# Performance work log

Hardware: AMD Instinct MI355X
Metric: run time of the kernel (lower is better)

The kernel has to match this reference:

```python
"""One inference step of a hybrid diffusion / flow-matching backbone (2 layers), shared weights.

Layer pattern (DEPTH layers, single mixer sub-layer each, adaLN-modulated pre-RMSNorm, gated residual):
  even layers: [multi-scale pooling mixer A (4 channel groups, windows 2/4/8/16) || 2-D neighbourhood
               attention B (8 heads, 8x16 clamped grid window + learned 2-D relative bias, plus all
               context keys in one softmax)], one combined input projection, one output projection.
  odd layers:  [short gated conv mixer C (width-3 depthwise) || Conformer conv module D (GLU, width-31
               depthwise, LayerNorm, swish)], one combined input projection, one output projection.
  Every branch carries a SiLU gate path of its own width (Mamba-block widening) instead of an FFN.
  Context tokens are an un-noised prefix: same weights, modulated by c_ctx, read only context tokens.

Inputs:
  x_prompt (BATCH, SEQ, D_MODEL)            context tokens of new requests (group i)
  x_sample (DEC_BATCH, DEC_SEQ, D_MODEL)    noisy latent tokens on a (DEC_SEQ//GRID_W, GRID_W) grid (group ii)
  cache_k, cache_v (DEC_BATCH, N_EVEN, N_HEADS_B, PAST_LEN, HEAD_DIM_B)  cached context keys/values
  c (DEC_BATCH, D_MODEL) conditioning vectors; c_ctx (D_MODEL,) learned context modulation vector
  followed by the weights.
Outputs (tuple):
  y_prompt  (BATCH, SEQ, D_MODEL)
  y_sample  (DEC_BATCH, DEC_SEQ, D_MODEL)
  new_cache_k (BATCH, N_EVEN, N_HEADS_B, SEQ, HEAD_DIM_B)
  new_cache_v (BATCH, N_EVEN, N_HEADS_B, SEQ, HEAD_DIM_B)
"""
import jax, jax.numpy as jnp
from jax import lax

D_MODEL = 1024
BATCH = 16
SEQ = 256
DEPTH = 2
DEC_BATCH = 2
DEC_SEQ = 1024
PAST_LEN = 256

GRID_W = 64
W_A = D_MODEL // 2
N_POOL_GROUPS = 4
POOL_GROUP = W_A // N_POOL_GROUPS
POOL_HALF = (1, 2, 4, 8)
N_HEADS_B = 8
HEAD_DIM_B = (D_MODEL // 2) // N_HEADS_B
W_B = N_HEADS_B * HEAD_DIM_B
WIN_H = 8
WIN_W = 16
W_C = D_MODEL // 2
W_D = D_MODEL // 2
CONV_C = 3
CONV_D = 31
N_EVEN = (DEPTH + 1) // 2
N_ODD = DEPTH // 2
IN_EVEN = 2 * W_A + 4 * W_B
IN_ODD = 4 * W_C + 3 * W_D
EPS = 1e-6


def rmsnorm(x, g):
    xf = x.astype(jnp.float32)
    y = xf * lax.rsqrt(jnp.mean(xf * xf, axis=-1, keepdims=True) + EPS)
    return (y * g.astype(jnp.float32)).astype(x.dtype)


def layernorm(x, g, b):
    xf = x.astype(jnp.float32)
    mu = jnp.mean(xf, axis=-1, keepdims=True)
    var = jnp.mean(jnp.square(xf - mu), axis=-1, keepdims=True)
    y = (xf - mu) * lax.rsqrt(var + EPS)
    return (y * g.astype(jnp.float32) + b.astype(jnp.float32)).astype(x.dtype)


def modulated_norm(x, cond, norm_g, w_mod, b_mod):
    m = jax.nn.silu(cond) @ w_mod + b_mod
    shift, scale, gate = jnp.split(m, 3, axis=-1)
    return rmsnorm(x, norm_g) * (1 + scale) + shift, gate


def depthwise_conv(x, w, width):
    return lax.conv_general_dilated(x, w[:, None, :], window_strides=(1,),
                                    padding=[(width // 2, width // 2)],
                                    dimension_numbers=('NWC', 'WIO', 'NWC'),
                                    feature_group_count=x.shape[-1])


def pool_mixer(u, w_pool, pool_scale):
    bsz, t, _ = u.shape
    uf = u.astype(jnp.float32).reshape(bsz, t, N_POOL_GROUPS, POOL_GROUP)
    cs = jnp.concatenate([jnp.zeros((bsz, 1, N_POOL_GROUPS, POOL_GROUP), jnp.float32),
                          jnp.cumsum(uf, axis=1)], axis=1)
    pos = jnp.arange(t)[:, None]
    half = jnp.array(POOL_HALF, dtype=jnp.int32)[None, :]
    lo = jnp.clip(pos - half, 0, t)
    hi = jnp.clip(pos + half, 0, t)
    gidx = jnp.arange(N_POOL_GROUPS)[None, :]
    win_sum = cs[:, hi, gidx] - cs[:, lo, gidx]
    mean = win_sum / (hi - lo).astype(jnp.float32)[None, :, :, None]
    p = (mean - uf).astype(u.dtype)
    y = jnp.einsum('btgc,gcd->btgd', p, w_pool).reshape(bsz, t, W_A)
    return y * pool_scale


def context_attention(q, k, v):
    bsz, l = q.shape[:2]
    s = jnp.einsum('bqhd,bkhd->bhqk', q, k).astype(jnp.float32) * (HEAD_DIM_B ** -0.5)
    p = jax.nn.softmax(s, axis=-1).astype(v.dtype)
    return jnp.einsum('bhqk,bkhd->bqhd', p, v).reshape(bsz, l, W_B)


def neighbourhood_attention(q, k, v, kc, vc, rpb):
    bsz, t = q.shape[:2]
    rows = t // GRID_W
    kh = min(WIN_H, rows)
    kw = min(WIN_W, GRID_W)
    qg = q.reshape(bsz, rows, GRID_W, N_HEADS_B, HEAD_DIM_B)
    kg = k.reshape(bsz, rows, GRID_W, N_HEADS_B, HEAD_DIM_B)
    vg = v.reshape(bsz, rows, GRID_W, N_HEADS_B, HEAD_DIM_B)
    r = jnp.arange(rows)
    row_idx = jnp.clip(r - kh // 2, 0, rows - kh)[:, None] + jnp.arange(kh)[None, :]
    k_band = kg[:, row_idx]
    v_band = vg[:, row_idx]
    col = jnp.arange(GRID_W)
    col_start = jnp.clip(col - kw // 2, 0, GRID_W - kw)
    col_ok = (col[None, :] >= col_start[:, None]) & (col[None, :] < col_start[:, None] + kw)
    dr = row_idx - r[:, None] + (WIN_H - 1)
    dc = jnp.clip(col[None, :] - col[:, None], -(WIN_W - 1), WIN_W - 1) + (WIN_W - 1)
    bias = rpb[:, dr[:, None, :, None], dc[None, :, None, :]].astype(jnp.float32)
    scale = HEAD_DIM_B ** -0.5
    s_loc = jnp.einsum('brqhd,brkwhd->bhrqkw', qg, k_band).astype(jnp.float32) * scale + bias
    s_loc = jnp.where(col_ok[:, None, :], s_loc, -jnp.inf)
    s_ctx = jnp.einsum('brqhd,bhld->bhrql', qg, kc).astype(jnp.float32) * scale
    n_loc = kh * GRID_W
    s = jnp.concatenate([s_loc.reshape(bsz, N_HEADS_B, rows, GRID_W, n_loc), s_ctx], axis=-1)
    p = jax.nn.softmax(s, axis=-1).astype(v.dtype)
    p_loc = p[..., :n_loc].reshape(bsz, N_HEADS_B, rows, GRID_W, kh, GRID_W)
    p_ctx = p[..., n_loc:]
    o = (jnp.einsum('bhrqkw,brkwhd->brqhd', p_loc, v_band)
         + jnp.einsum('bhrql,bhld->brqhd', p_ctx, vc))
    return o.reshape(bsz, t, W_B)


def even_layer(x, cond, ctx_kv, norm_g, w_mod, b_mod, w_in, w_pool, pool_scale, rpb, w_out):
    bsz, t, _ = x.shape
    h, gate = modulated_norm(x, cond, norm_g, w_mod, b_mod)
    proj = h @ w_in
    u_a, g_a, q, k, v, g_b = jnp.split(
        proj, [W_A, 2 * W_A, 2 * W_A + W_B, 2 * W_A + 2 * W_B, 2 * W_A + 3 * W_B], axis=-1)
    q = q.reshape(bsz, t, N_HEADS_B, HEAD_DIM_B)
    k = k.reshape(bsz, t, N_HEADS_B, HEAD_DIM_B)
    v = v.reshape(bsz, t, N_HEADS_B, HEAD_DIM_B)
    a_out = pool_mixer(u_a, w_pool, pool_scale) * jax.nn.silu(g_a)
    if ctx_kv is None:
        att = context_attention(q, k, v)
        kv = (k.transpose(0, 2, 1, 3), v.transpose(0, 2, 1, 3))
    else:
        att = neighbourhood_attention(q, k, v, ctx_kv[0], ctx_kv[1], rpb)
        kv = None
    b_out = att * jax.nn.silu(g_b)
    y = jnp.concatenate([a_out, b_out], axis=-1) @ w_out
    return x + gate * y, kv


def odd_layer(x, cond, norm_g, w_mod, b_mod, w_in, conv_c, conv_d, conv_d_b, ln_g, ln_b, w_out):
    h, gate = modulated_norm(x, cond, norm_g, w_mod, b_mod)
    proj = h @ w_in
    b_c, c_c, x_c, g_c, a_d, b_d, g_d = jnp.split(
        proj, [W_C, 2 * W_C, 3 * W_C, 4 * W_C, 4 * W_C + W_D, 4 * W_C + 2 * W_D], axis=-1)
    c_out = b_c * depthwise_conv(c_c * x_c, conv_c, CONV_C) * jax.nn.silu(g_c)
    z = depthwise_conv(a_d * jax.nn.sigmoid(b_d), conv_d, CONV_D) + conv_d_b
    z = jax.nn.silu(layernorm(z, ln_g, ln_b))
    d_out = z * jax.nn.silu(g_d)
    y = jnp.concatenate([c_out, d_out], axis=-1) @ w_out
    return x + gate * y


def setup_inputs(seed: int = 0) -> dict:
    key = jax.random.key(seed)
    ks = jax.random.split(key, 24)
    nrm = lambda k, s: jax.random.normal(k, s, jnp.float32)
    D = D_MODEL
    return {
        "x_prompt": nrm(ks[0], (BATCH, SEQ, D)),
        "x_sample": nrm(ks[1], (DEC_BATCH, DEC_SEQ, D)),
        "cache_k": nrm(ks[2], (DEC_BATCH, N_EVEN, N_HEADS_B, PAST_LEN, HEAD_DIM_B)),
        "cache_v": nrm(ks[3], (DEC_BATCH, N_EVEN, N_HEADS_B, PAST_LEN, HEAD_DIM_B)),
        "c": nrm(ks[4], (DEC_BATCH, D)),
        "c_ctx": nrm(ks[5], (D,)),
        "norm_g": 1.0 + 0.02 * nrm(ks[6], (DEPTH, D)),
        "w_mod": 0.5 * D ** -0.5 * nrm(ks[7], (DEPTH, D, 3 * D)),
        "b_mod": 0.02 * nrm(ks[8], (DEPTH, 3 * D)),
        "w_in_even": D ** -0.5 * nrm(ks[9], (N_EVEN, D, IN_EVEN)),
        "w_pool": POOL_GROUP ** -0.5 * nrm(ks[10], (N_EVEN, N_POOL_GROUPS, POOL_GROUP, POOL_GROUP)),
        "pool_scale": 1.0 + 0.1 * nrm(ks[11], (N_EVEN, W_A)),
        "rpb": 0.1 * nrm(ks[12], (N_EVEN, N_HEADS_B, 2 * WIN_H - 1, 2 * WIN_W - 1)),
        "w_out_even": (W_A + W_B) ** -0.5 * nrm(ks[13], (N_EVEN, W_A + W_B, D)),
        "w_in_odd": D ** -0.5 * nrm(ks[14], (N_ODD, D, IN_ODD)),
        "conv_c": CONV_C ** -0.5 * nrm(ks[15], (N_ODD, CONV_C, W_C)),
        "conv_d": CONV_D ** -0.5 * nrm(ks[16], (N_ODD, CONV_D, W_D)),
        "conv_d_b": 0.02 * nrm(ks[17], (N_ODD, W_D)),
        "ln_g": 1.0 + 0.02 * nrm(ks[18], (N_ODD, W_D)),
        "ln_b": 0.02 * nrm(ks[19], (N_ODD, W_D)),
        "w_out_odd": (W_C + W_D) ** -0.5 * nrm(ks[20], (N_ODD, W_C + W_D, D)),
        "final_g": 1.0 + 0.02 * nrm(ks[21], (D,)),
    }


def reference(x_prompt, x_sample, cache_k, cache_v, c, c_ctx, norm_g, w_mod, b_mod,
              w_in_even, w_pool, pool_scale, rpb, w_out_even, w_in_odd, conv_c, conv_d,
              conv_d_b, ln_g, ln_b, w_out_odd, final_g):
    cond_ctx = c_ctx[None, None, :]
    cond_lat = c[:, None, :]
    xp, xs = x_prompt, x_sample
    new_k, new_v = [], []
    for layer in range(DEPTH):
        i = layer // 2
        common = (norm_g[layer], w_mod[layer], b_mod[layer])
        if layer % 2 == 0:
            ew = (w_in_even[i], w_pool[i], pool_scale[i], rpb[i], w_out_even[i])
            xp, kv = even_layer(xp, cond_ctx, None, *common, *ew)
            new_k.append(kv[0])
            new_v.append(kv[1])
            xs, _ = even_layer(xs, cond_lat, (cache_k[:, i], cache_v[:, i]), *common, *ew)
        else:
            ow = (w_in_odd[i], conv_c[i], conv_d[i], conv_d_b[i], ln_g[i], ln_b[i], w_out_odd[i])
            xp = odd_layer(xp, cond_ctx, *common, *ow)
            xs = odd_layer(xs, cond_lat, *common, *ow)
    y_prompt = rmsnorm(xp, final_g)
    y_sample = rmsnorm(xs, final_g)
    new_cache_k = jnp.stack(new_k, axis=1)
    new_cache_v = jnp.stack(new_v, axis=1)
    return (y_prompt, y_sample, new_cache_k, new_cache_v)
```

## Files before the change

### kernel.hip

```cpp
#include <hip/hip_runtime.h>
#include <hip/hip_cooperative_groups.h>
#include <cstdio>
namespace cg = cooperative_groups;

#define PROBE_REPEAT 0x00
#define PROBE_SYNC2 0
#ifndef MULTI_LAUNCH
#define MULTI_LAUNCH 0
#endif

typedef unsigned short u16;
using bf16x8 = __attribute__((ext_vector_type(8))) short;
using f32x4 = __attribute__((ext_vector_type(4))) float;
using u32x4 = __attribute__((ext_vector_type(4))) unsigned;
using u32x2 = __attribute__((ext_vector_type(2))) unsigned;

constexpr int D = 1024;
constexpr int NP = 4096;
constexpr int NS = 2048;
constexpr int NTOK = NP + NS;
constexpr int IN_E = 3072;
constexpr int IN_O = 3584;
constexpr int NTHR = 256;
constexpr int SMEM_BYTES = 64 * 1024;
// ... 28 lines not shown
__device__ __forceinline__ float wave_sum(float v) {
#pragma unroll
  for (int o = 32; o >= 1; o >>= 1) v += __shfl_xor(v, o);
  return v;
}
__device__ __forceinline__ int cond_of_token(int tok) { return tok < NP ? 0 : 1 + ((tok - NP) >> 10); }

__device__ void mod_unit(const P& p, int u, float* sm) {
  const int layer = u / 96, cg32 = u % 96;
  const int tid = threadIdx.x;
  float* sc = sm;
  float* red = sm + 3 * 1024;
  __syncthreads();
#pragma unroll
  for (int q = 0; q < 12; ++q) {
    const int i = tid + q * NTHR;
    const int cv = i >> 10, k = i & 1023;
    const float v = (cv == 0) ? p.c_ctx[k] : p.c[(cv - 1) * 1024 + k];
    sc[i] = silu_f(v);
  }
  __syncthreads();
  const int cq = tid & 7, ks = tid >> 3;
  const float* W = p.w_mod + (size_t)layer * 1024 * 3072 + cg32 * 32 + cq * 4;
  float a[3][4] = {};
#pragma unroll 8
  for (int i = 0; i < 32; ++i) {
    int k = ks * 32 + i;
    using nf4 = __attribute__((ext_vector_type(4))) float;
    const nf4 wq = __builtin_nontemporal_load(reinterpret_cast<const nf4*>(W + (size_t)k * 3072));
    float4 w = make_float4(wq.x, wq.y, wq.z, wq.w);
#pragma unroll
    for (int cv = 0; cv < 3; ++cv) {
      float s = sc[cv * 1024 + k];
      a[cv][0] += s * w.x; a[cv][1] += s * w.y; a[cv][2] += s * w.z; a[cv][3] += s * w.w;
    }
  }
#pragma unroll
  for (int cv = 0; cv < 3; ++cv)
#pragma unroll
    for (int j = 0; j < 4; ++j) {
      float v = a[cv][j];
      v += __shfl_xor(v, 8); v += __shfl_xor(v, 16); v += __shfl_xor(v, 32);
      a[cv][j] = v;
    }
  const int lane = tid & 63, wid = tid >> 6;
  if (lane < 8) {
#pragma unroll
    for (int cv = 0; cv < 3; ++cv)
#pragma unroll
      for (int j = 0; j < 4; ++j) red[wid * 96 + cv * 32 + lane * 4 + j] = a[cv][j];
  }
  __syncthreads();
  if (tid < 96) {
    int cv = tid >> 5, col = tid & 31;
    float v = red[tid] + red[96 + tid] + red[192 + tid] + red[288 + tid];
    int n = cg32 * 32 + col;
    v += p.b_mod[layer * 3072 + n];
    p.mod[(layer * 3 + cv) * 3072 + n] = v;
  }
}

__device__ __forceinline__ int perm_row_general(int s) {
  const int tile = s >> 7, c = s & 127, wc = c >> 6, q = c & 63;
  const int n = ((q >> 5) << 1) | ((q >> 2) & 1), i = (((q >> 3) & 3) << 2) | (q & 3);
  return tile * 128 + wc * 64 + n * 16 + i;
}
__device__ __forceinline__ int perm_row_odd(int s) {
  if (s >= 3072) return perm_row_general(s);
  const int region = s >> 9, ch = s & 511;
  const int type = (region == 0 || region == 3) ? 0 : (region <= 2 ? 1 : 2);
  const int member = (region == 0 || region == 1 || region == 4) ? 0 : 1;
  const int chunk = ch >> 6, wc = (ch >> 5) & 1, cw = ch & 31;
  const int n = member * 2 + ((cw >> 2) & 1), i = ((cw >> 3) << 2) | (cw & 3);
  return (type * 8 + chunk) * 128 + wc * 64 + n * 16 + i;
}
template <int MODE>
__device__ void transpose_tile(const float* __restrict__ src, u16* __restrict__ dst, int K, int N, int t, float* sm) {
  const int tid = threadIdx.x;
  const int ntn = N >> 6;
  const int k0 = (t / ntn) * 64, n0 = (t % ntn) * 64;
  __syncthreads();
  {
    const int r = tid >> 4, c4 = tid & 15;
#pragma unroll
    for (int i = 0; i < 4; ++i) {
      int k = r + 16 * i;
      using nf4 = __attribute__((ext_vector_type(4))) float;
      const nf4 vq = __builtin_nontemporal_load(reinterpret_cast<const nf4*>(src + (size_t)(k0 + k) * N + n0 + c4 * 4));
      float4 v = make_float4(vq.x, vq.y, vq.z, vq.w);
      float* d = sm + k * 65 + c4 * 4;
      d[0] = v.x; d[1] = v.y; d[2] = v.z; d[3] = v.w;
    }
  }
  __syncthreads();
  {
    const int kc = tid & 7, nl = tid >> 3;
#pragma unroll
    for (int i = 0; i < 2; ++i) {
      int n = nl + 32 * i;
      float v[8];
#pragma unroll
      for (int j = 0; j < 8; ++j) v[j] = sm[(kc * 8 + j) * 65 + n];
      u32x4 o;
      o.x = pack2(v[0], v[1]); o.y = pack2(v[2], v[3]); o.z = pack2(v[4], v[5]); o.w = pack2(v[6], v[7]);
      const int drow = MODE == 0 ? (n0 + n) : (MODE == 1 ? perm_row_general(n0 + n) : perm_row_odd(n0 + n));
      *reinterpret_cast<u32x4*>(dst + (size_t)drow * K + k0 + kc * 8) = o;
    }
  }
}

__device__ void phase0(const P& p, char* smem) {
  float* sm = reinterpret_cast<float*>(smem);
  constexpr int T0 = 192, T1 = T0 + 768, T2 = T1 + 256, T3 = T2 + 896, T4 = T3 + 256, T5 = T4 + 16;
  for (int u = blockIdx.x; u < T5; u += gridDim.x) {
    if (u < T0) mod_unit(p, u, sm);
    else if (u < T1) transpose_tile<1>(p.w_in_even, p.wt_in_even, 1024, 3072, u - T0, sm);
    else if (u < T2) transpose_tile<1>(p.w_out_even, p.wt_out_even, 1024, 1024, u - T1, sm);
    else if (u < T3) transpose_tile<2>(p.w_in_odd, p.wt_in_odd, 1024, 3584, u - T2, sm);
    else if (u < T4) transpose_tile<1>(p.w_out_odd, p.wt_out_odd, 1024, 1024, u - T3, sm);
    else { int t = u - T4; int g = t >> 2; transpose_tile<0>(p.w_pool + g * 16384, p.wpt + g * 16384, 128, 128, t & 3, sm); }
  }
}

__device__ void phase_norm(const P& p, int layer, const float* xa, const float* xb) {
  const int lane = threadIdx.x & 63, wid = threadIdx.x >> 6;
  if (layer == 0) {
    for (int prow = blockIdx.x * 4 + wid; prow < IN_O; prow += gridDim.x * 4) {
      const u16* wrow = p.wt_in_odd + (size_t)prow * D + lane * 16;
      const u32x4 w0 = *reinterpret_cast<const u32x4*>(wrow), w1 = *reinterpret_cast<const u32x4*>(wrow + 8);
      const float wf[16] = {bflo(w0.x), bfhi(w0.x), bflo(w0.y), bfhi(w0.y), bflo(w0.z), bfhi(w0.z), bflo(w0.w), bfhi(w0.w),
                            bflo(w1.x), bfhi(w1.x), bflo(w1.y), bfhi(w1.y), bflo(w1.z), bfhi(w1.z), bflo(w1.w), bfhi(w1.w)};
#pragma unroll
      for (int cv = 0; cv < 3; ++cv) {
        const float* sh = p.mod + (size_t)(3 + cv) * 3072 + lane * 16;
        float a = 0.f;
#pragma unroll
        for (int q = 0; q < 4; ++q) {
          const float4 s4 = *reinterpret_cast<const float4*>(sh + q * 4);
          a += s4.x * wf[q * 4] + s4.y * wf[q * 4 + 1] + s4.z * wf[q * 4 + 2] + s4.w * wf[q * 4 + 3];
        }
        a = wave_sum(a);
        if (lane == 0) p.bias1[cv * IN_O + prow] = a;
      }
    }
    for (int i = blockIdx.x * NTHR + threadIdx.x; i < 2 * 32768; i += gridDim.x * NTHR) {
      const float* src = (i < 32768 ? p.cache_k : p.cache_v) + (size_t)(i & 32767) * 8;
      u16* dst = (i < 32768 ? p.kcb : p.vcb) + (size_t)(i & 32767) * 8;
      const float4 a = *reinterpret_cast<const float4*>(src), c = *reinterpret_cast<const float4*>(src + 4);
      u32x4 o; o.x = pack2(a.x, a.y); o.y = pack2(a.z, a.w); o.z = pack2(c.x, c.y); o.w = pack2(c.z, c.w);
      *reinterpret_cast<u32x4*>(dst) = o;
    }
  }
  const float* g = p.norm_g + layer * 1024;
  for (int tok = blockIdx.x * 4 + wid; tok < NTOK; tok += gridDim.x * 4) {
    const float* x = tok < NP ? xa + (size_t)tok * D : xb + (size_t)(tok - NP) * D;
    const float* m = p.mod + (size_t)(layer * 3 + cond_of_token(tok)) * 3072;
    float4 v[4], ggv[4], shv[4], scv[4];
    float ss = 0.f;
#pragma unroll
    for (int i = 0; i < 4; ++i) {
      const int k = i * 256 + lane * 4;
      v[i] = *reinterpret_cast<const float4*>(x + k);
      ggv[i] = *reinterpret_cast<const float4*>(g + k);
      shv[i] = *reinterpret_cast<const float4*>(m + k);
      scv[i] = *reinterpret_cast<const float4*>(m + 1024 + k);
    }
#pragma unroll
    for (int i = 0; i < 4; ++i) ss += v[i].x * v[i].x + v[i].y * v[i].y + v[i].z * v[i].z + v[i].w * v[i].w;
    ss = wave_sum(ss);
    const float rinv = rsqrtf(ss * (1.f / 1024.f) + 1e-6f);
#pragma unroll
    for (int i = 0; i < 4; ++i) {
      const int k = i * 256 + lane * 4;
      const float4 gg = ggv[i], sh = shv[i], sc = scv[i];
      float h0 = v[i].x * rinv * gg.x * (1.f + sc.x) + sh.x;
      float h1 = v[i].y * rinv * gg.y * (1.f + sc.y) + sh.y;
      float h2 = v[i].z * rinv * gg.z * (1.f + sc.z) + sh.z;
      float h3 = v[i].w * rinv * gg.w * (1.f + sc.w) + sh.w;
      u32x2 o; o.x = pack2(h0, h1); o.y = pack2(h2, h3);
      *reinterpret_cast<u32x2*>(p.h + (size_t)tok * D + k) = o;
    }
  }
}

template <int EPI, int BM>
__device__ void gemm_phase(const P& p, const u16* __restrict__ A, const u16* __restrict__ Bt, int N, char* smem) {
  constexpr int K = 1024, BK = 64;
  const int tid = threadIdx.x, wid = tid >> 6, lane = tid & 63, wr = wid >> 1, wc = wid & 1, fr = lane & 15, fq = lane >> 4;
  const int NT = N >> 7;
  constexpr int MI = BM / 32;
  constexpr int NAL = BM / 32;
  const int ntiles = (NTOK / BM) * NT;
  const int srow = tid >> 3;
  const int schunk = (tid & 7) ^ ((tid >> 4) & 7);
  const u16* ga = nullptr; const u16* gb = nullptr;
  if ((int)blockIdx.x < ntiles) {
    const int mt0 = blockIdx.x / NT, nt0 = blockIdx.x % NT;
    ga = A + (size_t)(mt0 * BM + srow) * K + schunk * 8;
    gb = Bt + (size_t)(nt0 * 128 + srow) * K + schunk * 8;
    __syncthreads();
#pragma unroll
    for (int i = 0; i < NAL; ++i)
      __builtin_amdgcn_global_load_lds((const unsigned*)(ga + (size_t)(32 * i) * K), (unsigned*)(smem + i * 4096 + tid * 16), 16, 0, 0);
#pragma unroll
    for (int i = 0; i < 4; ++i)
      __builtin_amdgcn_global_load_lds((const unsigned*)(gb + (size_t)(32 * i) * K), (unsigned*)(smem + 16384 + i * 4096 + tid * 16), 16, 0, 0);
  }
  for (int tile = blockIdx.x; tile < ntiles; tile += gridDim.x) {
    const int mt = tile / NT, nt = tile % NT;
    const int brow = mt * BM, bcol = nt * 128;
    f32x4 acc[MI][4] = {};
    for (int t = 0; t < K / BK; ++t) {
      char* SA = smem + (t & 1) * 32768;
      char* SB = SA + 16384;
      asm volatile("s_waitcnt vmcnt(0)" ::: "memory");
      __syncthreads();
      if (t + 1 < K / BK) {
        char* NA = smem + ((t + 1) & 1) * 32768;
#pragma unroll
        for (int i = 0; i < NAL; ++i)
          __builtin_amdgcn_global_load_lds((const unsigned*)(ga + (size_t)(32 * i) * K + (t + 1) * BK), (unsigned*)(NA + i * 4096 + tid * 16), 16, 0, 0);
#pragma unroll
        for (int i = 0; i < 4; ++i)
          __builtin_amdgcn_global_load_lds((const unsigned*)(gb + (size_t)(32 * i) * K + (t + 1) * BK), (unsigned*)(NA + 16384 + i * 4096 + tid * 16), 16, 0, 0);
      } else {
        const int tn = tile + gridDim.x;
        if (tn < ntiles) {
          const int mtn = tn / NT, ntn = tn % NT;
          ga = A + (size_t)(mtn * BM + srow) * K + schunk * 8;
          gb = Bt + (size_t)(ntn * 128 + srow) * K + schunk * 8;
#pragma unroll
          for (int i = 0; i < NAL; ++i)
            __builtin_amdgcn_global_load_lds((const unsigned*)(ga + (size_t)(32 * i) * K), (unsigned*)(smem + i * 4096 + tid * 16), 16, 0, 0);
#pragma unroll
          for (int i = 0; i < 4; ++i)
            __builtin_amdgcn_global_load_lds((const unsigned*)(gb + (size_t)(32 * i) * K), (unsigned*)(smem + 16384 + i * 4096 + tid * 16), 16, 0, 0);
        }
      }
      {
        bf16x8 af[2][MI], bfr[2][4];
#pragma unroll
        for (int kk = 0; kk < 2; ++kk) {
#pragma unroll
          for (int n = 0; n < 4; ++n) {
            const int r = wc * 64 + n * 16 + fr;
            bfr[kk][n] = *reinterpret_cast<const bf16x8*>(SB + r * 128 + (((kk * 4 + fq) ^ ((r >> 1) & 7)) << 4));
          }
#pragma unroll
          for (int m = 0; m < MI; ++m) {
            const int r = wr * (BM / 2) + m * 16 + fr;
            af[kk][m] = *reinterpret_cast<const bf16x8*>(SA + r * 128 + (((kk * 4 + fq) ^ ((r >> 1) & 7)) << 4));
          }
        }
#pragma unroll
        for (int kk = 0; kk < 2; ++kk)
#pragma unroll
          for (int m = 0; m < MI; ++m)
#pragma unroll
            for (int n = 0; n < 4; ++n) acc[m][n] = __builtin_amdgcn_mfma_f32_16x16x32_bf16(bfr[kk][n], af[kk][m], acc[m][n], 0, 0, 0);
        __builtin_amdgcn_sched_group_barrier(0x100, MI + 4, 0);
#pragma unroll
        for (int i = 0; i < MI + 4; ++i) {
          __builtin_amdgcn_sched_group_barrier(0x008, 2, 0);
          __builtin_amdgcn_sched_group_barrier(0x100, 1, 0);
        }
        __builtin_amdgcn_sched_group_barrier(0x008, 8 * MI - 2 * (MI + 4), 0);
      }
    }
    if (EPI == 0) {
      const bool gate_tile = (nt >= 4 && nt < 8) || nt >= 20;
#pragma unroll
      for (int m = 0; m < MI; ++m) {
        const int row = brow + wr * (BM / 2) + m * 16 + fr;
#pragma unroll
        for (int np = 0; np < 2; ++np) {
          const int col = bcol + wc * 64 + np * 32 + fq * 8;
          float v[8];
#pragma unroll
          for (int j = 0; j < 4; ++j) { v[j] = acc[m][np * 2][j]; v[4 + j] = acc[m][np * 2 + 1][j]; }
          if (gate_tile) {
#pragma unroll
            for (int j = 0; j < 8; ++j) v[j] = silu_f(v[j]);
          }
          u32x4 o; o.x = pack2(v[0], v[1]); o.y = pack2(v[2], v[3]); o.z = pack2(v[4], v[5]); o.w = pack2(v[6], v[7]);
          *reinterpret_cast<u32x4*>(p.proj + (size_t)row * IN_E + col) = o;
          if (brow < NP && nt >= 12 && nt < 20) {
            const bool isv = nt >= 16;
            float* dst = p.out + (size_t)NTOK * D + (isv ? (size_t)16 * 8 * 256 * 64 : 0);
            const int cc = col - (isv ? 2048 : 1536);
            const int b = row >> 8, tt = row & 255, hh = cc >> 6, dd = cc & 63;
            float* d2 = dst + (((size_t)b * 8 + hh) * 256 + tt) * 64 + dd;
            *reinterpret_cast<float4*>(d2) = make_float4(v[0], v[1], v[2], v[3]);
            *reinterpret_cast<float4*>(d2 + 4) = make_float4(v[4], v[5], v[6], v[7]);
          }
        }
      }
    } else if (EPI == 2) {
      {
        const int cv = cond_of_token(brow);
        float rinv[MI];
#pragma unroll
        for (int m = 0; m < MI; ++m) {
          const float* rs = p.rowss + (size_t)(brow + wr * (BM / 2) + m * 16 + fr) * 16;
          const float4 a = *reinterpret_cast<const float4*>(rs), b2 = *reinterpret_cast<const float4*>(rs + 4);
          const float4 c2 = *reinterpret_cast<const float4*>(rs + 8), d2 = *reinterpret_cast<const float4*>(rs + 12);
          const float tot = (a.x + a.y + a.z + a.w) + (b2.x + b2.y + b2.z + b2.w) + (c2.x + c2.y + c2.z + c2.w) + (d2.x + d2.y + d2.z + d2.w);
          rinv[m] = rsqrtf(tot * (1.f / 1024.f) + 1e-6f);
        }
#pragma unroll
        for (int n = 0; n < 4; ++n) {
          const float4 bz = *reinterpret_cast<const float4*>(p.bias1 + (size_t)cv * IN_O + bcol + wc * 64 + n * 16 + fq * 4);
#pragma unroll
          for (int m = 0; m < MI; ++m) {
            acc[m][n][0] = acc[m][n][0] * rinv[m] + bz.x; acc[m][n][1] = acc[m][n][1] * rinv[m] + bz.y;
            acc[m][n][2] = acc[m][n][2] * rinv[m] + bz.z; acc[m][n][3] = acc[m][n][3] * rinv[m] + bz.w;
          }
        }
      }
      if (nt < 24) {
        const int type = nt >> 3, chunk = nt & 7;
#pragma unroll
        for (int m = 0; m < MI; ++m) {
          const int row = brow + wr * (BM / 2) + m * 16 + fr;
          float v[8];
#pragma unroll
          for (int nl = 0; nl < 2; ++nl)
#pragma unroll
            for (int j = 0; j < 4; ++j) {
              const float a = acc[m][nl][j], b = acc[m][2 + nl][j];
              v[nl * 4 + j] = type == 0 ? a * silu_f(b) : (type == 1 ? a * b : a * sigmoid_f(b));
            }
          u32x4 o; o.x = pack2(v[0], v[1]); o.y = pack2(v[2], v[3]); o.z = pack2(v[4], v[5]); o.w = pack2(v[6], v[7]);
          *reinterpret_cast<u32x4*>(p.proj + (size_t)row * 2048 + type * 512 + chunk * 64 + wc * 32 + fq * 8) = o;
        }
      } else {
#pragma unroll
        for (int m = 0; m < MI; ++m) {
          const int row = brow + wr * (BM / 2) + m * 16 + fr;
#pragma unroll
          for (int np = 0; np < 2; ++np) {
            float v[8];
#pragma unroll
            for (int j = 0; j < 4; ++j) { v[j] = silu_f(acc[m][np * 2][j]); v[4 + j] = silu_f(acc[m][np * 2 + 1][j]); }
            u32x4 o; o.x = pack2(v[0], v[1]); o.y = pack2(v[2], v[3]); o.z = pack2(v[4], v[5]); o.w = pack2(v[6], v[7]);
            *reinterpret_cast<u32x4*>(p.proj + (size_t)row * 2048 + 1536 + (nt - 24) * 128 + wc * 64 + np * 32 + fq * 8) = o;
          }
        }
      }
    } else {
      const int layer = (EPI == 1) ? 0 : 1;
      float ssq[MI] = {};
#pragma unroll
      for (int np = 0; np < 2; ++np) {
        const int col = bcol + wc * 64 + np * 32 + fq * 8;
        float4 n0 = {}, n1 = {};
        if (EPI == 1) { n0 = *reinterpret_cast<const float4*>(p.norm_g + 1024 + col); n1 = *reinterpret_cast<const float4*>(p.norm_g + 1024 + col + 4); }
#pragma unroll
        for (int m = 0; m < MI; ++m) {
          const int row = brow + wr * (BM / 2) + m * 16 + fr;
          const int cv = cond_of_token(row);
          const float* gate = p.mod + (size_t)(layer * 3 + cv) * 3072 + 2048 + col;
          const float4 g0 = *reinterpret_cast<const float4*>(gate);
          const float4 g1 = *reinterpret_cast<const float4*>(gate + 4);
          const float* xin = (EPI == 1) ? (row < NP ? p.x_prompt + (size_t)row * D + col : p.x_sample + (size_t)(row - NP) * D + col)
                                        : p.x1 + (size_t)row * D + col;
          const float4 x0 = *reinterpret_cast<const float4*>(xin);
          const float4 x1v = *reinterpret_cast<const float4*>(xin + 4);
          float4 o0, o1;
          o0.x = x0.x + g0.x * acc[m][np * 2][0]; o0.y = x0.y + g0.y * acc[m][np * 2][1];
          o0.z = x0.z + g0.z * acc[m][np * 2][2]; o0.w = x0.w + g0.w * acc[m][np * 2][3];
          o1.x = x1v.x + g1.x * acc[m][np * 2 + 1][0]; o1.y = x1v.y + g1.y * acc[m][np * 2 + 1][1];
          o1.z = x1v.z + g1.z * acc[m][np * 2 + 1][2]; o1.w = x1v.w + g1.w * acc[m][np * 2 + 1][3];
          float* xo = p.x1 + (size_t)row * D + col;
          *reinterpret_cast<float4*>(xo) = o0;
          *reinterpret_cast<float4*>(xo + 4) = o1;
          if (EPI == 1) {
            const float* sc = p.mod + (size_t)(3 + cv) * 3072 + 1024 + col;
            const float4 s0 = *reinterpret_cast<const float4*>(sc), s1 = *reinterpret_cast<const float4*>(sc + 4);
            ssq[m] += o0.x * o0.x + o0.y * o0.y + o0.z * o0.z + o0.w * o0.w + o1.x * o1.x + o1.y * o1.y + o1.z * o1.z + o1.w * o1.w;
            u32x4 hv;
            hv.x = pack2(o0.x * n0.x * (1.f + s0.x), o0.y * n0.y * (1.f + s0.y)); hv.y = pack2(o0.z * n0.z * (1.f + s0.z), o0.w * n0.w * (1.f + s0.w));
// ... 222 lines not shown
    pk.z = pack2(sum[4] * inv - uu[4], sum[5] * inv - uu[5]);
    pk.w = pack2(sum[6] * inv - uu[6], sum[7] * inv - uu[7]);
    const bf16x8 af = __builtin_bit_cast(bf16x8, pk);
#pragma unroll
    for (int n = 0; n < 8; ++n) {
      const bf16x8 bfr = *reinterpret_cast<const bf16x8*>(W + (n * 16 + fr) * 272 + (ks * 4 + fq) * 16);
      acc[n] = __builtin_amdgcn_mfma_f32_16x16x32_bf16(bfr, af, acc[n], 0, 0, 0);
    }
  }
#pragma unroll
  for (int n = 0; n < 8; ++n) {
    const int dd = G * 128 + n * 16 + fq * 4;
    const float4 ps = *reinterpret_cast<const float4*>(p.pool_scale + dd);
    const u32x2 ga = *reinterpret_cast<const u32x2*>(p.proj + (size_t)t * IN_E + 512 + dd);
    u32x2 ov;
    ov.x = pack2(acc[n][0] * ps.x * bflo(ga.x), acc[n][1] * ps.y * bfhi(ga.x));
    ov.y = pack2(acc[n][2] * ps.z * bflo(ga.y), acc[n][3] * ps.w * bfhi(ga.y));
    *reinterpret_cast<u32x2*>(p.cat + (size_t)t * D + dd) = ov;
  }
}

__device__ void phase_even_mix(const P& p, char* smem) {
  if (gridDim.x == 512) {
    const int bx = blockIdx.x;
    if (bx < 256) {
      attn_unit<1>(p, bx, smem);
      const int q = bx, g = q & 3, tile = q >> 2;
      if (g == 0) pool_unit<0>(p, tile, smem); else if (g == 1) pool_unit<1>(p, tile, smem); else if (g == 2) pool_unit<2>(p, tile, smem); else pool_unit<3>(p, tile, smem);
    } else {
      attn_unit<0>(p, (bx - 256) * 2, smem);
      attn_unit<0>(p, (bx - 256) * 2 + 1, smem);
      if (bx < 384) {
        const int q = bx, g = q & 3, tile = q >> 2;
        if (g == 0) pool_unit<0>(p, tile, smem); else if (g == 1) pool_unit<1>(p, tile, smem); else if (g == 2) pool_unit<2>(p, tile, smem); else pool_unit<3>(p, tile, smem);
      }
    }
    return;
  }
  constexpr int U_N = 256, U_C = 512, U_P = 384;
  for (int u = blockIdx.x; u < U_N + U_C + U_P; u += gridDim.x) {
    if (u < U_N) attn_unit<1>(p, u, smem);
    else if (u < U_N + U_C) attn_unit<0>(p, u - U_N, smem);
    else {
      const int q = u - U_N - U_C, g = q & 3, tile = q >> 2;
      if (g == 0) pool_unit<0>(p, tile, smem); else if (g == 1) pool_unit<1>(p, tile, smem); else if (g == 2) pool_unit<2>(p, tile, smem); else pool_unit<3>(p, tile, smem);
    }
  }
}

__device__ void odd_unit(const P& p, int u, char* smem) {
  int tid = threadIdx.x;
  asm volatile("" : "+v"(tid));
  const int lane = tid & 63, wid = tid >> 6;
  u16* G = reinterpret_cast<u16*>(smem);
  float* red = reinterpret_cast<float*>(smem + 46 * 1024);
  const int t0 = u * 16;
  int sb, se;
  if (t0 < NP) { sb = t0 & ~255; se = sb + 256; } else { sb = NP + ((t0 - NP) & ~1023); se = sb + 1024; }
  const int ch = tid * 2;
  u32x4 sv[12];
#pragma unroll
  for (int i = 0; i < 12; ++i) {
    const int c = tid + i * NTHR, rr = c >> 6, c16 = c & 63;
    const int tt = t0 - 15 + rr;
    sv[i] = u32x4{0u, 0u, 0u, 0u};
    if (c < 46 * 64 && tt >= sb && tt < se) sv[i] = *reinterpret_cast<const u32x4*>(p.proj + (size_t)tt * 2048 + 1024 + c16 * 8);
  }
  unsigned cxw[18], bww[16], gdw[16];
#pragma unroll
  for (int q = 0; q < 18; ++q) {
    const int tt = t0 + q - 1;
    cxw[q] = 0u;
    if (tt >= sb && tt < se) cxw[q] = *reinterpret_cast<const unsigned*>(p.proj + (size_t)tt * 2048 + 512 + ch);
  }
#pragma unroll
  for (int i = 0; i < 16; ++i) {
    bww[i] = *reinterpret_cast<const unsigned*>(p.proj + (size_t)(t0 + i) * 2048 + ch);
    gdw[i] = *reinterpret_cast<const unsigned*>(p.proj + (size_t)(t0 + i) * 2048 + 1536 + ch);
  }
  float2 w[31];
#pragma unroll
  for (int j = 0; j < 31; ++j) w[j] = *reinterpret_cast<const float2*>(p.conv_d + j * 512 + ch);
  const float2 bias = *reinterpret_cast<const float2*>(p.conv_d_b + ch);
  const float2 lg = *reinterpret_cast<const float2*>(p.ln_g + ch);
  const float2 lb = *reinterpret_cast<const float2*>(p.ln_b + ch);
  const float2 wc0 = *reinterpret_cast<const float2*>(p.conv_c + ch);
  const float2 wc1 = *reinterpret_cast<const float2*>(p.conv_c + 512 + ch);
  const float2 wc2 = *reinterpret_cast<const float2*>(p.conv_c + 1024 + ch);
  __syncthreads();
#pragma unroll
  for (int i = 0; i < 12; ++i) {
    const int c = tid + i * NTHR, rr = c >> 6, c16 = c & 63;
    if (c < 46 * 64) *reinterpret_cast<u32x4*>(G + rr * 512 + c16 * 8) = sv[i];
  }
#pragma unroll
  for (int i = 0; i < 16; ++i) {
    const int tok = t0 + i;
    const float c0 = bflo(bww[i]) * (wc0.x * bflo(cxw[i]) + wc1.x * bflo(cxw[i + 1]) + wc2.x * bflo(cxw[i + 2]));
    const float c1 = bfhi(bww[i]) * (wc0.y * bfhi(cxw[i]) + wc1.y * bfhi(cxw[i + 1]) + wc2.y * bfhi(cxw[i + 2]));
    *reinterpret_cast<unsigned*>(p.cat + (size_t)tok * D + ch) = pack2(c0, c1);
  }
  __syncthreads();
#pragma unroll
  for (int hf = 0; hf < 2; ++hf) {
    float2 z[8];
#pragma unroll
    for (int i = 0; i < 8; ++i) z[i] = bias;
    const u16* Gh = G + hf * 8 * 512 + ch;
#pragma unroll
    for (int r = 0; r < 38; ++r) {
      const unsigned gv = *reinterpret_cast<const unsigned*>(Gh + r * 512);
      const float g0 = bflo(gv), g1 = bfhi(gv);
#pragma unroll
      for (int i = 0; i < 8; ++i) {
        const int j = r - i;
        if (j >= 0 && j <= 30) { z[i].x += w[j].x * g0; z[i].y += w[j].y * g1; }
      }
    }
    float* rd = red + hf * 64;
#pragma unroll
    for (int i = 0; i < 8; ++i) {
      const float sv2 = wave_sum(z[i].x + z[i].y);
      if (lane == 0) rd[wid * 8 + i] = sv2;
    }
    __syncthreads();
    float mu[8];
#pragma unroll
    for (int i = 0; i < 8; ++i) mu[i] = (rd[i] + rd[8 + i] + rd[16 + i] + rd[24 + i]) * (1.f / 512.f);
#pragma unroll
    for (int i = 0; i < 8; ++i) {
      const float d0 = z[i].x - mu[i], d1 = z[i].y - mu[i];
      const float sv2 = wave_sum(d0 * d0 + d1 * d1);
      if (lane == 0) rd[32 + wid * 8 + i] = sv2;
    }
    __syncthreads();
#pragma unroll
    for (int i = 0; i < 8; ++i) {
      const float rstd = rsqrtf((rd[32 + i] + rd[40 + i] + rd[48 + i] + rd[56 + i]) * (1.f / 512.f) + 1e-6f);
      const int tok = t0 + hf * 8 + i;
      const unsigned gd = gdw[hf * 8 + i];
      const float l0 = (z[i].x - mu[i]) * rstd * lg.x + lb.x;
      const float l1 = (z[i].y - mu[i]) * rstd * lg.y + lb.y;
      *reinterpret_cast<unsigned*>(p.cat + (size_t)tok * D + 512 + ch) = pack2(silu_f(l0) * bflo(gd), silu_f(l1) * bfhi(gd));
    }
  }
}

__device__ void phase_odd_mix(const P& p, char* smem) {
  for (int u = blockIdx.x; u < NTOK / 16; u += gridDim.x) odd_unit(p, u, smem);
}

__device__ void phase_final(const P& p) {
  const int lane = threadIdx.x & 63, wid = threadIdx.x >> 6;
  for (int tok = blockIdx.x * 4 + wid; tok < NTOK; tok += gridDim.x * 4) {
    const float* x = p.x1 + (size_t)tok * D;
    float4 v[4];
    float ss = 0.f;
#pragma unroll
    for (int i = 0; i < 4; ++i) {
      v[i] = *reinterpret_cast<const float4*>(x + i * 256 + lane * 4);
      ss += v[i].x * v[i].x + v[i].y * v[i].y + v[i].z * v[i].z + v[i].w * v[i].w;
    }
    ss = wave_sum(ss);
    const float rinv = rsqrtf(ss * (1.f / 1024.f) + 1e-6f);
#pragma unroll
    for (int i = 0; i < 4; ++i) {
      const int k = i * 256 + lane * 4;
      float4 gg = *reinterpret_cast<const float4*>(p.final_g + k);
      float4 o = make_float4(v[i].x * rinv * gg.x, v[i].y * rinv * gg.y, v[i].z * rinv * gg.z, v[i].w * rinv * gg.w);
      *reinterpret_cast<float4*>(p.out + (size_t)tok * D + k) = o;
    }
  }
}

#define XB_TMO      128
#define XB_XCNT(j)  (256  + 64 * (j))
#define XB_XSUB(j)  (1280 + 64 * (j))
#define XB_XGEN(j)  (2304 + 64 * (j))
#define XB_TOP      3328
#define XB_TOPGEN   3392
#define XCD_BAR_WORDS 3456
#define XB_SPIN_CAP (1u << 18)
#define LAS __attribute__((address_space(3)))

__device__ __forceinline__ unsigned xb_ld(unsigned* p)              { return __hip_atomic_load(p, __ATOMIC_RELAXED, __HIP_MEMORY_SCOPE_AGENT); }
__device__ __forceinline__ unsigned xb_add(unsigned* p, unsigned v) { return __hip_atomic_fetch_add(p, v, __ATOMIC_RELAXED, __HIP_MEMORY_SCOPE_AGENT); }
__device__ __forceinline__ unsigned xb_xcc_id() { return (unsigned)__builtin_amdgcn_s_getreg((3 << 11) | 20) & 0xFu; }
#define XB_SPIN(cond, bar) do { unsigned _sp = 0; while (cond) { __builtin_amdgcn_s_sleep(1); \
    if ((++_sp & 255u) == 0u) { if (xb_ld(&(bar)[XB_TMO])) break; if (_sp > XB_SPIN_CAP) { atomicAdd(&(bar)[XB_TMO], 1u); break; } } } } while (0)

struct XcdBarrier {
    unsigned* bar; unsigned x;
    unsigned nloc, nx;
    volatile unsigned* st;
};

__device__ __forceinline__ XcdBarrier xcd_barrier_post(unsigned* bar, volatile unsigned* st) {
    XcdBarrier b; b.bar = bar; b.x = xb_xcc_id(); b.st = st; b.nloc = 0u; b.nx = 0u;
    if (threadIdx.x == 0) (void)xb_add(&bar[XB_XCNT(b.x)], 1u);
    return b;
}
__device__ __forceinline__ void xcd_barrier_complete(unsigned* bar, unsigned x, unsigned& nloc, unsigned& nx) {
    const unsigned G = gridDim.x * gridDim.y * gridDim.z;
    unsigned sum, cnt, mine, sp = 0u;
    for (;;) {
        sum = 0u; cnt = 0u; mine = 0u;
#pragma unroll
        for (unsigned j = 0; j < 16; ++j) { const unsigned c = xb_ld(&bar[XB_XCNT(j)]); sum += c; cnt += (c > 0u) ? 1u : 0u; mine = (j == x) ? c : mine; }
        if (sum == G) break;
        __builtin_amdgcn_s_sleep(1);
        if ((++sp & 255u) == 0u) { if (xb_ld(&bar[XB_TMO])) break; if (sp > XB_SPIN_CAP) { atomicAdd(&bar[XB_TMO], 1u); break; } }
    }
    nloc = mine > 0u ? mine : 1u; nx = cnt > 0u ? cnt : 1u;
}

__device__ __forceinline__ void xcd_barrier(XcdBarrier& b) {
    asm volatile("s_waitcnt vmcnt(0)" ::: "memory");
    __syncthreads();
    if (threadIdx.x == 0) {
        unsigned* bar = b.bar;
        __builtin_amdgcn_s_waitcnt(0);
        unsigned nloc = b.nloc, nx = b.nx;
        if (nloc == 0u) { xcd_barrier_complete(bar, b.x, nloc, nx); b.nloc = nloc; b.nx = nx; }
        const unsigned old = xb_add(&bar[XB_XSUB(b.x)], 1u);
        const unsigned gen = old / nloc;
        if (old + 1u == (gen + 1u) * nloc) {
            __builtin_amdgcn_fence(__ATOMIC_RELEASE, "agent");
            asm volatile("s_waitcnt vmcnt(0)" ::: "memory");
            const unsigned og = xb_add(&bar[XB_TOP], 1u);
            const unsigned tg = og / nx;
            if (og + 1u == (tg + 1u) * nx) xb_add(&bar[XB_TOPGEN], 1u);
            else XB_SPIN(xb_ld(&bar[XB_TOPGEN]) == tg, bar);
            __builtin_amdgcn_fence(__ATOMIC_ACQUIRE, "agent");
            xb_add(&bar[XB_XGEN(b.x)], 1u);
            asm volatile("s_waitcnt vmcnt(0)" ::: "memory");
        } else {
            XB_SPIN(xb_ld(&bar[XB_XGEN(b.x)]) == gen, bar);
            __builtin_amdgcn_fence(__ATOMIC_ACQUIRE, "agent");
            asm volatile("s_waitcnt vmcnt(0)" ::: "memory");
        }
    }
    __syncthreads();
}


template <int PH>
__device__ __forceinline__ void run_phase(const P& p, char* smem) {
  if (PH == 0) phase0(p, smem);
  if (PH == 1) phase_norm(p, 0, p.x_prompt, p.x_sample);
  if (PH == 2) gemm_phase<0, 128>(p, p.h, p.wt_in_even, IN_E, smem);
  if (PH == 3) phase_even_mix(p, smem);
  if (PH == 4) gemm_phase<1, 96>(p, p.cat, p.wt_out_even, D, smem);
  if (PH == 6) gemm_phase<2, 128>(p, p.h, p.wt_in_odd, IN_O, smem);
  if (PH == 7) phase_odd_mix(p, smem);
  if (PH == 8) gemm_phase<3, 96>(p, p.cat, p.wt_out_odd, D, smem);
  if (PH == 9) phase_final(p);
}

__global__ void __launch_bounds__(NTHR, 2) mega_kernel(P p) {
  __shared__ __attribute__((aligned(16))) char smem[SMEM_BYTES];
  cg::grid_group grid = cg::this_grid();
  XcdBarrier xb = xcd_barrier_post(p.bar, (volatile unsigned*)(p.bar + XCD_BAR_WORDS + 64 * blockIdx.x));
  if (p.use_cg) grid.sync();
#define RUNP(PH) do { run_phase<PH>(p, smem); if ((PROBE_REPEAT >> PH) & 1) { xcd_barrier(xb); run_phase<PH>(p, smem); } } while (0)
#define GSYNC() do { xcd_barrier(xb); if (PROBE_SYNC2) xcd_barrier(xb); } while (0)
  RUNP(0); GSYNC();
  RUNP(1); GSYNC();
  RUNP(2); GSYNC();
  RUNP(3); GSYNC();
  RUNP(4); GSYNC();
  RUNP(6); GSYNC();
  RUNP(7); GSYNC();
  run_phase<8>(p, smem); GSYNC();
  RUNP(9);
}

template <int PH>
__global__ void __launch_bounds__(NTHR, 2) phase_kernel(P p) {
  __shared__ __attribute__((aligned(16))) char smem[SMEM_BYTES];
  run_phase<PH>(p, smem);
}

constexpr int BAR_TOTAL_WORDS = XCD_BAR_WORDS + 64 * 2048;
static inline size_t align_up(size_t x) { return (x + 255) & ~(size_t)255; }

extern "C" void kernel_launch(void* const* d_in, const int* in_sizes, int n_in, void* d_out, int out_size, void* d_ws,
                              size_t ws_size, hipStream_t stream) {
  P p{};
  const float** f = reinterpret_cast<const float**>(&p);
  for (int i = 0; i < 22; ++i) f[i] = (const float*)d_in[i];
  p.out = (float*)d_out;
  char* w = (char*)d_ws;
  size_t off = 0;
  p.mod = (float*)(w + off); off = align_up(off + (size_t)2 * 3 * 3072 * 4);
  p.wt_in_even = (u16*)(w + off); off = align_up(off + (size_t)IN_E * D * 2);
  p.wt_out_even = (u16*)(w + off); off = align_up(off + (size_t)D * D * 2);
  p.wt_in_odd = (u16*)(w + off); off = align_up(off + (size_t)IN_O * D * 2);
  p.wt_out_odd = (u16*)(w + off); off = align_up(off + (size_t)D * D * 2);
  p.wpt = (u16*)(w + off); off = align_up(off + (size_t)4 * 128 * 128 * 2);
  p.h = (u16*)(w + off); off = align_up(off + (size_t)NTOK * D * 2);
  p.proj = (u16*)(w + off); off = align_up(off + (size_t)NTOK * IN_O * 2);
  p.cat = (u16*)(w + off); off = align_up(off + (size_t)NTOK * D * 2);
  p.x1 = (float*)(w + off); off = align_up(off + (size_t)NTOK * D * 4);
  p.kcb = (u16*)(w + off); off = align_up(off + (size_t)262144 * 2);
  p.vcb = (u16*)(w + off); off = align_up(off + (size_t)262144 * 2);
  p.rowss = (float*)(w + off); off = align_up(off + (size_t)NTOK * 16 * 4);
  p.bias1 = (float*)(w + off); off = align_up(off + (size_t)3 * IN_O * 4);
// ... 31 lines not shown
```

Before: 324.8 us.

## Partition token rows across XCDs so each chiplet reuses its own L2 slice

When the grid size is a multiple of 8, blocks are grouped by blockIdx&7, which is taken to be the XCD they are dispatched to. Each group is given a contiguous slice of 768 token rows in the norm, GEMM and final-norm phases, so activation rows written and later read by one chiplet stay in that chiplet's L2. The GEMM tile order becomes M-fastest inside each XCD's row slice. This relies on the round-robin block-to-XCD mapping and on the row slices splitting evenly across tiles. It may also reduce load balance within each XCD.

```diff
diff --git a/kernel.hip b/kernel.hip
--- a/kernel.hip
+++ b/kernel.hip
@@ -204,7 +204,10 @@
     }
   }
   const float* g = p.norm_g + layer * 1024;
-  for (int tok = blockIdx.x * 4 + wid; tok < NTOK; tok += gridDim.x * 4) {
+  const bool xpart = (gridDim.x & 7) == 0;
+  const int nrow = xpart ? 768 : NTOK, rstep = xpart ? (int)(gridDim.x >> 3) * 4 : (int)gridDim.x * 4;
+  for (int rr = (xpart ? (int)(blockIdx.x >> 3) : (int)blockIdx.x) * 4 + wid; rr < nrow; rr += rstep) {
+    const int tok = xpart ? (int)(blockIdx.x & 7) * 768 + rr : rr;
     const float* x = tok < NP ? xa + (size_t)tok * D : xb + (size_t)(tok - NP) * D;
     const float* m = p.mod + (size_t)(layer * 3 + cond_of_token(tok)) * 3072;
     float4 v[4], ggv[4], shv[4], scv[4];
@@ -245,9 +248,15 @@
   const int ntiles = (NTOK / BM) * NT;
   const int srow = tid >> 3;
   const int schunk = (tid & 7) ^ ((tid >> 4) & 7);
+  const bool xpart = (gridDim.x & 7) == 0;
+  constexpr int MPX = 768 / BM;
+  const int xcd = blockIdx.x & 7;
+  const int jfirst = xpart ? (int)(blockIdx.x >> 3) : (int)blockIdx.x;
+  const int jstep = xpart ? (int)(gridDim.x >> 3) : (int)gridDim.x;
+  const int jend = xpart ? MPX * NT : ntiles;
   const u16* ga = nullptr; const u16* gb = nullptr;
-  if ((int)blockIdx.x < ntiles) {
-    const int mt0 = blockIdx.x / NT, nt0 = blockIdx.x % NT;
+  if (jfirst < jend) {
+    const int mt0 = xpart ? xcd * MPX + jfirst % MPX : jfirst / NT, nt0 = xpart ? jfirst / MPX : jfirst % NT;
     ga = A + (size_t)(mt0 * BM + srow) * K + schunk * 8;
     gb = Bt + (size_t)(nt0 * 128 + srow) * K + schunk * 8;
     __syncthreads();
@@ -258,8 +267,8 @@
     for (int i = 0; i < 4; ++i)
       __builtin_amdgcn_global_load_lds((const unsigned*)(gb + (size_t)(32 * i) * K), (unsigned*)(smem + 16384 + i * 4096 + tid * 16), 16, 0, 0);
   }
-  for (int tile = blockIdx.x; tile < ntiles; tile += gridDim.x) {
-    const int mt = tile / NT, nt = tile % NT;
+  for (int tile = jfirst; tile < jend; tile += jstep) {
+    const int mt = xpart ? xcd * MPX + tile % MPX : tile / NT, nt = xpart ? tile / MPX : tile % NT;
     const int brow = mt * BM, bcol = nt * 128;
     f32x4 acc[MI][4] = {};
     for (int t = 0; t < K / BK; ++t) {
@@ -276,9 +285,9 @@
         for (int i = 0; i < 4; ++i)
           __builtin_amdgcn_global_load_lds((const unsigned*)(gb + (size_t)(32 * i) * K + (t + 1) * BK), (unsigned*)(NA + 16384 + i * 4096 + tid * 16), 16, 0, 0);
       } else {
-        const int tn = tile + gridDim.x;
-        if (tn < ntiles) {
-          const int mtn = tn / NT, ntn = tn % NT;
+        const int tn = tile + jstep;
+        if (tn < jend) {
+          const int mtn = xpart ? xcd * MPX + tn % MPX : tn / NT, ntn = xpart ? tn / MPX : tn % NT;
           ga = A + (size_t)(mtn * BM + srow) * K + schunk * 8;
           gb = Bt + (size_t)(ntn * 128 + srow) * K + schunk * 8;
 #pragma unroll
@@ -807,7 +816,10 @@
 
 __device__ void phase_final(const P& p) {
   const int lane = threadIdx.x & 63, wid = threadIdx.x >> 6;
-  for (int tok = blockIdx.x * 4 + wid; tok < NTOK; tok += gridDim.x * 4) {
+  const bool xpart = (gridDim.x & 7) == 0;
+  const int nrow = xpart ? 768 : NTOK, rstep = xpart ? (int)(gridDim.x >> 3) * 4 : (int)gridDim.x * 4;
+  for (int rr = (xpart ? (int)(blockIdx.x >> 3) : (int)blockIdx.x) * 4 + wid; rr < nrow; rr += rstep) {
+    const int tok = xpart ? (int)(blockIdx.x & 7) * 768 + rr : rr;
     const float* x = p.x1 + (size_t)tok * D;
     float4 v[4];
     float ss = 0.f;
```

Measured after the change: 319.3 us. About the same (-1.7%).
